# Kernel tuning notes

Measured on AMD Instinct MI355X. Metric: run time of the kernel, lower is better.

The kernel has to match this reference:

```python
"""Hybrid decoder trunk: DEPTH layers with parallel head groups (Hymba-style) that mix
three token mixers in every layer, followed by a gated conv-MLP channel mixer, all with
sandwich RMSNorm.

Per layer:
  h   = RMSNorm_pre(x)
  p   = h @ w_in  (one combined projection; columns split among head groups)
  pool group  (4 channel groups x 64): causal trailing mean over 2/4/8/16 positions minus token,
              per-group 64x64 linear map, per-channel scale
  conv group  (4 heads x 64): B * causal_dwconv3(C * u)
  attn group  (8 query heads / 2 kv heads x 64): sliding-window (128) GQA, NoPE, learned
              per-head attention sinks, banded 128-blocks
  x   = x + RMSNorm_post(concat(pool, conv, attn) @ w_o)
  x   = x + RMSNorm_post(W_down(silu(g) * v)),  [g, v] = causal_dwconv3(RMSNorm_pre(x) @ W_up) + b

Inputs: x (BATCH, SEQ, D_MODEL) float32 and per-layer parameters stacked on a leading DEPTH axis.
Output: (BATCH, SEQ, D_MODEL).
"""
import jax, jax.numpy as jnp
from jax import lax

D_MODEL = 1024
BATCH = 8
SEQ = 4096
DEPTH = 4

MIX_WIDTH = D_MODEL
POOL_WINDOWS = (2, 4, 8, 16)
N_POOL_GROUPS = 4
POOL_WIDTH = D_MODEL // 4
POOL_GROUP = POOL_WIDTH // N_POOL_GROUPS
CONV_WIDTH = D_MODEL // 4
CONV_K = 3
HEAD_DIM = 64
N_Q_HEADS = (D_MODEL // 2) // HEAD_DIM
N_KV_HEADS = 2
GQA_GROUP = N_Q_HEADS // N_KV_HEADS
Q_WIDTH = N_Q_HEADS * HEAD_DIM
KV_WIDTH = N_KV_HEADS * HEAD_DIM
WINDOW = 128
BLOCK = 128
IN_SIZES = (POOL_WIDTH, CONV_WIDTH, CONV_WIDTH, CONV_WIDTH, Q_WIDTH, KV_WIDTH, KV_WIDTH)
IN_WIDTH = POOL_WIDTH + 3 * CONV_WIDTH + Q_WIDTH + 2 * KV_WIDTH
D_FF = 2816
EPS = 1e-6
NEG_INF = -1e30


def rms_norm(x, g):
    xf = x.astype(jnp.float32)
    y = xf * lax.rsqrt(jnp.mean(xf * xf, axis=-1, keepdims=True) + EPS)
    return (y * g.astype(jnp.float32)).astype(x.dtype)


def causal_dwconv(u, w):
    k = w.shape[0]
    s = u.shape[1]
    up = jnp.pad(u, ((0, 0), (k - 1, 0), (0, 0)))
    y = up[:, 0:s, :] * w[0]
    for j in range(1, k):
        y = y + up[:, j:j + s, :] * w[j]
    return y


def pool_mixer(u, w_grp, scale):
    bn, s, _ = u.shape
    uf = u.astype(jnp.float32)
    cs = jnp.pad(jnp.cumsum(uf, axis=1), ((0, 0), (1, 0), (0, 0)))
    cnt_base = jnp.arange(1, s + 1, dtype=jnp.int32)
    outs = []
    for g, w in enumerate(POOL_WINDOWS):
        c = cs[:, :, g * POOL_GROUP:(g + 1) * POOL_GROUP]
        lagged = jnp.pad(c, ((0, 0), (w - 1, 0), (0, 0)))[:, :s, :]
        cnt = jnp.minimum(cnt_base, w).astype(jnp.float32)
        mean = (c[:, 1:, :] - lagged) / cnt[None, :, None]
        outs.append(mean - uf[:, :, g * POOL_GROUP:(g + 1) * POOL_GROUP])
    d = jnp.stack(outs, axis=2)
    y = jnp.einsum('bsgc,gcd->bsgd', d, w_grp.astype(jnp.float32)).reshape(bn, s, POOL_WIDTH)
    return (y * scale.astype(jnp.float32)).astype(u.dtype)


def swa_sink_attention(q, k, v, sinks):
    bn, s, _ = q.shape
    nb = s // BLOCK
    qb = q.reshape(bn, nb, BLOCK, N_KV_HEADS, GQA_GROUP, HEAD_DIM)
    kb = k.reshape(bn, nb, BLOCK, N_KV_HEADS, HEAD_DIM)
    vb = v.reshape(bn, nb, BLOCK, N_KV_HEADS, HEAD_DIM)
    pad = ((0, 0), (1, 0), (0, 0), (0, 0), (0, 0))
    kk = jnp.concatenate([jnp.pad(kb, pad)[:, :nb], kb], axis=2)
    vv = jnp.concatenate([jnp.pad(vb, pad)[:, :nb], vb], axis=2)
    scores = jnp.einsum('bnqhgd,bnkhd->bnhgqk', qb, kk,
                        preferred_element_type=jnp.float32) * (HEAD_DIM ** -0.5)
    blk = jnp.arange(nb, dtype=jnp.int32)[:, None, None] * BLOCK
    qpos = blk + jnp.arange(BLOCK, dtype=jnp.int32)[None, :, None]
    kpos = blk - BLOCK + jnp.arange(2 * BLOCK, dtype=jnp.int32)[None, None, :]
    diff = qpos - kpos
    mask = (diff >= 0) & (diff < WINDOW) & (kpos >= 0)
    scores = jnp.where(mask[None, :, None, None, :, :], scores, NEG_INF)
    sink = jnp.broadcast_to(
        sinks.astype(jnp.float32).reshape(1, 1, N_KV_HEADS, GQA_GROUP, 1, 1),
        scores.shape[:-1] + (1,))
    probs = jax.nn.softmax(jnp.concatenate([scores, sink], axis=-1), axis=-1)[..., :2 * BLOCK]
    out = jnp.einsum('bnhgqk,bnkhd->bnqhgd', probs.astype(vv.dtype), vv)
    return out.reshape(bn, s, Q_WIDTH)


def setup_inputs(seed: int = 0) -> dict:
    key = jax.random.key(seed)
    ks = jax.random.split(key, 16)
    f32 = jnp.float32

    def nrm(k, shape, scale):
        return jax.random.normal(k, shape, f32) * scale

    def gain(k, width):
        return 1.0 + 0.1 * jax.random.normal(k, (DEPTH, width), f32)

    return {
        "x": nrm(ks[0], (BATCH, SEQ, D_MODEL), 1.0),
        "norm_mix_pre": gain(ks[1], D_MODEL),
        "w_in": nrm(ks[2], (DEPTH, D_MODEL, IN_WIDTH), D_MODEL ** -0.5),
        "pool_w": nrm(ks[3], (DEPTH, N_POOL_GROUPS, POOL_GROUP, POOL_GROUP), POOL_GROUP ** -0.5),
        "pool_scale": gain(ks[4], POOL_WIDTH),
        "conv_w": nrm(ks[5], (DEPTH, CONV_K, CONV_WIDTH), CONV_K ** -0.5),
        "attn_sinks": nrm(ks[6], (DEPTH, N_Q_HEADS), 0.5),
        "w_o": nrm(ks[7], (DEPTH, MIX_WIDTH, D_MODEL), MIX_WIDTH ** -0.5),
        "norm_mix_post": gain(ks[8], D_MODEL),
        "norm_ffn_pre": gain(ks[9], D_MODEL),
        "ffn_w_up": nrm(ks[10], (DEPTH, D_MODEL, 2 * D_FF), D_MODEL ** -0.5),
        "ffn_conv_w": nrm(ks[11], (DEPTH, CONV_K, 2 * D_FF), CONV_K ** -0.5),
        "ffn_conv_b": nrm(ks[12], (DEPTH, 2 * D_FF), 0.02),
        "ffn_w_down": nrm(ks[13], (DEPTH, D_FF, D_MODEL), D_FF ** -0.5),
        "norm_ffn_post": gain(ks[14], D_MODEL),
    }


def reference(x, norm_mix_pre, w_in, pool_w, pool_scale, conv_w, attn_sinks, w_o,
              norm_mix_post, norm_ffn_pre, ffn_w_up, ffn_conv_w, ffn_conv_b, ffn_w_down,
              norm_ffn_post):
    offsets = []
    acc = 0
    for sz in IN_SIZES[:-1]:
        acc += sz
        offsets.append(acc)
    for l in range(DEPTH):
        h = rms_norm(x, norm_mix_pre[l])
        proj = jnp.einsum('bsd,de->bse', h, w_in[l])
        u_pool, g_b, g_c, u_conv, q, k, v = jnp.split(proj, offsets, axis=-1)
        y_pool = pool_mixer(u_pool, pool_w[l], pool_scale[l])
        y_conv = g_b * causal_dwconv(g_c * u_conv, conv_w[l])
        y_attn = swa_sink_attention(q, k, v, attn_sinks[l])
        mix = jnp.einsum('bse,ed->bsd', jnp.concatenate([y_pool, y_conv, y_attn], axis=-1), w_o[l])
        x = x + rms_norm(mix, norm_mix_post[l])
        h = rms_norm(x, norm_ffn_pre[l])
        up = causal_dwconv(jnp.einsum('bsd,df->bsf', h, ffn_w_up[l]), ffn_conv_w[l]) + ffn_conv_b[l]
        gate, val = jnp.split(up, 2, axis=-1)
        ff = jnp.einsum('bsf,fd->bsd', jax.nn.silu(gate) * val, ffn_w_down[l])
        x = x + rms_norm(ff, norm_ffn_post[l])
    return x
```

## Files before the change

### kernel.hip

```cpp
#include <hip/hip_runtime.h>
#include <hip/hip_cooperative_groups.h>
#include <cstdio>
#include <cstdint>
namespace cg = cooperative_groups;
namespace pg8 {
#define PG8_LAS __attribute__((address_space(3)))
typedef unsigned short bf16_t;
typedef short bf16x8 __attribute__((ext_vector_type(8)));
typedef float f32x4 __attribute__((ext_vector_type(4)));
typedef unsigned u32x4 __attribute__((ext_vector_type(4)));
constexpr int BM = 256, BK = 64, HALF = 128, HTB = HALF * BK * 2  , STAGE_BYTES = 8 * HTB, NXCD = 8, WGM = 8;

__host__ __device__ __forceinline__ int lds_byte(int r, int c) { const int st = (r >> 4) * 2 + (c >> 5), rr = r & 15, cc = c & 31, ob = rr * 64 + cc * 2; return st * 1024 + (ob ^ (((ob >> 9) & 1) << 5)); }
__host__ __device__ __forceinline__ void stage_rc(int b, int& R, int& C) { const int st = b / 1024, sb = b % 1024, swz = sb ^ (((sb >> 9) & 1) << 5); R = (st >> 1) * 16 + swz / 64; C = (st & 1) * 32 + (swz % 64) / 2; }
__host__ __device__ __forceinline__ int perm32(int rho) { const int n = rho >> 4, i = rho & 15; return 8 * (i >> 2) + 4 * n + (i & 3); }

struct Unit { int pm, pn; };
struct Gemm { const bf16_t* A; const bf16_t* Bt; int M, N, K; };

struct StaticOrder {
    int nM, nN, nwg, G, c;
    __host__ __device__ void init(int M, int N, int G_, int c_) { nM = M / BM; nN = N / BM; nwg = nM * nN; G = G_; c = c_; }
    __host__ __device__ bool next(int i, Unit& u) const {
        const long L = (long)i * G + c; if (L >= nwg) return false;
        int wgid = (int)L; { const int q = nwg / NXCD, r = nwg % NXCD, xcd = wgid % NXCD, off = wgid / NXCD; wgid = (xcd < r ? xcd * (q + 1) : r * (q + 1) + (xcd - r) * q) + off; }
        const int nig = WGM * nN, gid = wgid / nig, fm = gid * WGM, gsz = (nM - fm) < WGM ? (nM - fm) : WGM;
        u.pm = fm + ((wgid % nig) % gsz); u.pn = (wgid % nig) / gsz; return true;
    }
    __device__ __forceinline__ void a_ready(const Unit&) const {}
    __device__ __forceinline__ void done(const Unit&) const {}
};

__device__ __forceinline__ unsigned cvt_pk_bf16(float lo, float hi) { unsigned r; asm volatile("v_cvt_pk_bf16_f32 %0, %1, %2" : "=v"(r) : "v"(lo), "v"(hi)); return r; }
typedef float f32x2 __attribute__((ext_vector_type(2)));
typedef unsigned u32x2 __attribute__((ext_vector_type(2)));
struct EpiBf16 {
    static constexpr bool PERM = true, AFTER_DRAIN = false;
    bf16_t* O; int ldc; const float* rs;
    __device__ __forceinline__ void operator()(f32x4 (&acc)[2][2][4][2], const Unit& u, int wr, int wc, int fr, int fq) const {
        const int row0 = u.pm * BM + wr * 64 + fr; const int col0 = u.pn * BM + wc * 32 + 8 * fq;
#pragma unroll
        for (int ai = 0; ai < 2; ++ai)
#pragma unroll
            for (int m = 0; m < 4; ++m) { bf16_t* rowp = O + (size_t)(row0 + ai * HALF + m * 16) * ldc + col0;
                const float sc = rs ? rs[row0 + ai * HALF + m * 16] : 1.0f;
#pragma unroll
                for (int bj = 0; bj < 2; ++bj) { const f32x4 v0 = acc[ai][bj][m][0] * sc, v1 = acc[ai][bj][m][1] * sc;
                    u32x4 w; w.x = cvt_pk_bf16(v0[0], v0[1]); w.y = cvt_pk_bf16(v0[2], v0[3]); w.z = cvt_pk_bf16(v1[0], v1[1]); w.w = cvt_pk_bf16(v1[2], v1[3]);
                    *(u32x4*)(rowp + bj * HALF) = w; } }
    }
};

#ifndef ROT_DPP
#define ROT_DPP 0
#endif
__device__ __forceinline__ float rot_lane1(float v) { return __builtin_bit_cast(float, __builtin_amdgcn_update_dpp(0, __builtin_bit_cast(int, v), 0x121, 0xf, 0xf, false)); }
__device__ __forceinline__ float rot_lane2(float v) { return __builtin_bit_cast(float, __builtin_amdgcn_update_dpp(0, __builtin_bit_cast(int, v), 0x122, 0xf, 0xf, false)); }
struct EpiUpConv {
    static constexpr bool PERM = true, AFTER_DRAIN = false;
    static constexpr int FF = 2816, UPW = 5632;
    bf16_t* H; const float* cw; const float* cb; float* head; float* tail; PG8_LAS float* bnd; const float* rs;
    __device__ __forceinline__ void operator()(f32x4 (&acc)[2][2][4][2], const Unit& u, int wr, int wc, int fr, int fq) const {
#pragma unroll
        for (int ai = 0; ai < 2; ++ai)
#pragma unroll
            for (int m = 0; m < 4; ++m) { const float sc = rs[u.pm * BM + ai * HALF + wr * 64 + m * 16 + fr];
#pragma unroll
                for (int bj = 0; bj < 2; ++bj)
#pragma unroll
                    for (int n = 0; n < 2; ++n) acc[ai][bj][m][n] *= sc; }
        const int xcol = wc * 32 + 8 * fq;
        const int fcol = u.pn * 128 + xcol;
        if (fr >= 14) {
#pragma unroll
            for (int ai = 0; ai < 2; ++ai)
#pragma unroll
                for (int bj = 0; bj < 2; ++bj)
#pragma unroll
                    for (int n = 0; n < 2; ++n) *(PG8_LAS f32x4*)(bnd + ((2 * ai + wr) * 2 + (fr - 14)) * 256 + bj * 128 + xcol + 4 * n) = acc[ai][bj][3][n];
        }
        if (wr == 0 && fr < 2) {
#pragma unroll
            for (int bj = 0; bj < 2; ++bj)
#pragma unroll
                for (int n = 0; n < 2; ++n) *(f32x4*)(head + ((size_t)u.pm * 2 + fr) * UPW + bj * FF + fcol + 4 * n) = acc[0][bj][0][n];
        }
        if (wr == 1 && fr >= 14) {
#pragma unroll
            for (int bj = 0; bj < 2; ++bj)
#pragma unroll
                for (int n = 0; n < 2; ++n) *(f32x4*)(tail + ((size_t)u.pm * 2 + (fr - 14)) * UPW + bj * FF + fcol + 4 * n) = acc[1][bj][3][n];
        }
        asm volatile("s_waitcnt lgkmcnt(0)" ::: "memory"); __builtin_amdgcn_s_barrier(); asm volatile("" ::: "memory");
        u32x2 pk0[2][4];
#pragma unroll
        for (int n = 0; n < 2; ++n) {
            f32x4 w0[2], w1[2], w2[2], bb[2];
#pragma unroll
            for (int bj = 0; bj < 2; ++bj) { const int c = bj * FF + fcol + 4 * n;
                w0[bj] = *(const f32x4*)(cw + c); w1[bj] = *(const f32x4*)(cw + UPW + c); w2[bj] = *(const f32x4*)(cw + 2 * UPW + c); bb[bj] = *(const f32x4*)(cb + c); }
#pragma unroll
            for (int ai = 0; ai < 2; ++ai) {
                const int blk = 2 * ai + wr;
                f32x4 y[2][4];
#pragma unroll
                for (int bj = 0; bj < 2; ++bj) {
                    f32x4 pr1 = (f32x4){0.f, 0.f, 0.f, 0.f}, pr2 = (f32x4){0.f, 0.f, 0.f, 0.f};
                    if (blk > 0) {
                        pr1 = *(const PG8_LAS f32x4*)(bnd + ((blk - 1) * 2 + 1) * 256 + bj * 128 + xcol + 4 * n);
                        pr2 = *(const PG8_LAS f32x4*)(bnd + ((blk - 1) * 2 + (fr == 0 ? 0 : 1)) * 256 + bj * 128 + xcol + 4 * n);
                    }
#pragma unroll
                    for (int m = 0; m < 4; ++m) {
                        const f32x4 cur = acc[ai][bj][m][n]; f32x4 r1, r2;
#pragma unroll
                        for (int j = 0; j < 4; ++j) { r1[j] = rot_lane1(cur[j]); r2[j] = rot_lane2(cur[j]); }
                        const f32x4 p1 = fr >= 1 ? r1 : pr1, p2 = fr >= 2 ? r2 : pr2;
                        y[bj][m] = w2[bj] * cur + w1[bj] * p1 + w0[bj] * p2 + bb[bj];
                        pr1 = r1; pr2 = r2;
                    }
                }
#pragma unroll
                for (int m = 0; m < 4; ++m) {
                    f32x4 hv;
#pragma unroll
                    for (int j = 0; j < 4; ++j) { const float g = y[0][m][j]; hv[j] = g * __builtin_amdgcn_rcpf(1.0f + __builtin_amdgcn_exp2f(-1.4426950408889634f * g)) * y[1][m][j]; }
                    if (n == 0) { pk0[ai][m].x = cvt_pk_bf16(hv[0], hv[1]); pk0[ai][m].y = cvt_pk_bf16(hv[2], hv[3]); }
                    else { u32x4 w; w.x = pk0[ai][m].x; w.y = pk0[ai][m].y; w.z = cvt_pk_bf16(hv[0], hv[1]); w.w = cvt_pk_bf16(hv[2], hv[3]);
                        const int row = u.pm * BM + ai * HALF + wr * 64 + m * 16 + fr;
                        *(u32x4*)(H + (size_t)row * FF + fcol) = w; }
                }
            }
        }
    }
};

template <class Epi, class Sched, bool ALIGN_EPI = false, bool SP2 = false>
__device__ __forceinline__ void gemm_phase(PG8_LAS unsigned char* lds, const Gemm g, const Sched& S, const Epi& E, const int tid) {
    const int wid = __builtin_amdgcn_readfirstlane(tid >> 6), lane = tid & 63, wr = wid >> 2, wc = wid & 3, fr = lane & 15, fq = lane >> 4;
    const int K = g.K, nt = K / BK;
    unsigned voffA[2], voffB[2];
#pragma unroll
    for (int i = 0; i < 2; ++i) { int R, C; stage_rc(tid * 16 + i * 8192, R, C); const int Rb = Epi::PERM ? ((R & ~31) + perm32(R & 31)) : R;
        voffA[i] = (unsigned)(R * K + C) * 2u; voffB[i] = (unsigned)(Rb * K + C) * 2u; }
    const size_t kstep = (size_t)(BK * 2);
    const size_t hstep = (size_t)HALF * K * 2;
    const size_t tstep = 2 * hstep;
    const unsigned ldsw = (unsigned)wid * 1024u;
    const int aoff = lds_byte(wr * 64 + fr, fq * 8), boff = lds_byte(wc * 32 + fr, fq * 8);
#define PG8_SA(b, h) (((b) * 2 + (h)) * HTB)
#define PG8_SB(b, h) ((4 + (b) * 2 + (h)) * HTB)
#define PG8_STAGE(bufoff, gbase, voff) do { _Pragma("unroll") for (int _i = 0; _i < 2; ++_i) \
        __builtin_amdgcn_global_load_lds((const unsigned*)((const char*)(gbase) + (voff)[_i]), (PG8_LAS unsigned*)(lds + (bufoff) + ldsw + _i * 8192), 16, 0, 0); } while (0)
#define PG8_LDA(dst, b, h) do { _Pragma("unroll") for (int m = 0; m < 4; ++m) _Pragma("unroll") for (int k = 0; k < 2; ++k) dst[m][k] = *(const PG8_LAS bf16x8*)(lds + PG8_SA(b, h) + aoff + m * 2048 + k * 1024); } while (0)
#define PG8_LDB(dst, b, h) do { _Pragma("unroll") for (int n = 0; n < 2; ++n) _Pragma("unroll") for (int k = 0; k < 2; ++k) dst[n][k] = *(const PG8_LAS bf16x8*)(lds + PG8_SB(b, h) + boff + n * 2048 + k * 1024); } while (0)
#define PG8_MMA(ai, bj, At, Bt) do { __builtin_amdgcn_s_setprio(1); _Pragma("unroll") for (int m = 0; m < 4; ++m) _Pragma("unroll") for (int n = 0; n < 2; ++n) _Pragma("unroll") for (int k = 0; k < 2; ++k) \
        acc[ai][bj][m][n] = __builtin_amdgcn_mfma_f32_16x16x32_bf16(Bt[n][k], At[m][k], acc[ai][bj][m][n], 0, 0, 0); __builtin_amdgcn_s_setprio(0); } while (0)
#define PG8_WAIT_V(n) asm volatile("s_waitcnt vmcnt(" #n ")" ::: "memory")
#define PG8_WAIT_L(n) asm volatile("s_waitcnt lgkmcnt(" #n ")" ::: "memory")
#define PG8_BAR __builtin_amdgcn_s_barrier()
#define PG8_SCHED __builtin_amdgcn_sched_barrier(0)
    Unit cur, nxt; int ui = 0;
    if (!S.next(0, cur)) return;
    f32x4 acc[2][2][4][2];
#pragma unroll
    for (int a = 0; a < 2; ++a)
#pragma unroll
        for (int b = 0; b < 2; ++b)
#pragma unroll
            for (int m = 0; m < 4; ++m)
#pragma unroll
                for (int n = 0; n < 2; ++n) acc[a][b][m][n] = (f32x4){0.f, 0.f, 0.f, 0.f};
    bf16x8 At[4][2], B0[2][2], B1[2][2];
    const char* cA = (const char*)g.A + (size_t)cur.pm * tstep; const char* cB = (const char*)g.Bt + (size_t)cur.pn * tstep;
    S.a_ready(cur);
    if constexpr (SP2) {
        PG8_STAGE(PG8_SB(0, 0), cB, voffB); PG8_STAGE(PG8_SB(0, 1), cB + hstep, voffB); PG8_STAGE(PG8_SA(0, 0), cA, voffA); PG8_STAGE(PG8_SA(0, 1), cA + hstep, voffA);
        if (wr == 1) PG8_BAR;
        PG8_WAIT_V(2); PG8_BAR;
        PG8_STAGE(PG8_SB(1, 0), cB + kstep, voffB); PG8_STAGE(PG8_SA(1, 0), cA + kstep, voffA); PG8_STAGE(PG8_SB(1, 1), cB + hstep + kstep, voffB);
        PG8_WAIT_V(6); PG8_BAR;
    } else {
        PG8_STAGE(PG8_SB(0, 0), cB, voffB); PG8_STAGE(PG8_SA(0, 0), cA, voffA); PG8_STAGE(PG8_SB(0, 1), cB + hstep, voffB); PG8_STAGE(PG8_SA(0, 1), cA + hstep, voffA);
        if (wr == 1) PG8_BAR;
        PG8_WAIT_V(4); PG8_BAR;
        PG8_STAGE(PG8_SB(1, 0), cB + kstep, voffB); PG8_STAGE(PG8_SA(1, 0), cA + kstep, voffA); PG8_STAGE(PG8_SB(1, 1), cB + hstep + kstep, voffB);
        PG8_WAIT_V(6); PG8_BAR;
    }
    for (;;) {
        const bool has_next = S.next(ui + 1, nxt);
        const char* nA = has_next ? (const char*)g.A + (size_t)nxt.pm * tstep : cA; const char* nB = has_next ? (const char*)g.Bt + (size_t)nxt.pn * tstep : cB;
        for (int t = 0; t < nt; t += 2) {
            const bool last = (t == nt - 2);
            const char* a1 = cA + (size_t)(t + 1) * kstep;
            const char* a2 = last ? nA : cA + (size_t)(t + 2) * kstep; const char* b2 = last ? nB : cB + (size_t)(t + 2) * kstep;
            const char* a3 = a2 + kstep; const char* b3 = b2 + kstep;
            if (last && has_next) S.a_ready(nxt);
            if constexpr (SP2) {
            PG8_LDB(B0, 0, 0); PG8_LDB(B1, 0, 1); PG8_SCHED; PG8_LDA(At, 0, 0); PG8_STAGE(PG8_SA(1, 1), a1 + hstep, voffA);
            PG8_WAIT_V(8); PG8_WAIT_L(0); PG8_BAR; PG8_MMA(0, 0, At, B0); PG8_MMA(0, 1, At, B1); PG8_BAR; PG8_SCHED;
            PG8_LDA(At, 0, 1); PG8_STAGE(PG8_SB(0, 0), b2, voffB); PG8_STAGE(PG8_SB(0, 1), b2 + hstep, voffB); PG8_STAGE(PG8_SA(0, 0), a2, voffA);
            PG8_WAIT_V(8); PG8_WAIT_L(0); PG8_BAR; PG8_MMA(1, 0, At, B0); PG8_MMA(1, 1, At, B1); PG8_BAR; PG8_SCHED;
            PG8_LDB(B0, 1, 0); PG8_LDB(B1, 1, 1); PG8_SCHED; PG8_LDA(At, 1, 0); PG8_STAGE(PG8_SA(0, 1), a2 + hstep, voffA);
            PG8_WAIT_V(8); PG8_WAIT_L(0); PG8_BAR; PG8_MMA(0, 0, At, B0); PG8_MMA(0, 1, At, B1); PG8_BAR; PG8_SCHED;
            PG8_LDA(At, 1, 1); PG8_STAGE(PG8_SB(1, 0), b3, voffB); PG8_STAGE(PG8_SB(1, 1), b3 + hstep, voffB); PG8_STAGE(PG8_SA(1, 0), a3, voffA);
            PG8_WAIT_V(8); PG8_WAIT_L(0); PG8_BAR; PG8_MMA(1, 0, At, B0); PG8_MMA(1, 1, At, B1); PG8_BAR; PG8_SCHED;
            } else {
            PG8_LDB(B0, 0, 0); PG8_SCHED; PG8_LDA(At, 0, 0); PG8_STAGE(PG8_SA(1, 1), a1 + hstep, voffA);
            PG8_WAIT_L(8); PG8_BAR; PG8_WAIT_L(0); PG8_MMA(0, 0, At, B0); PG8_BAR; PG8_SCHED;
            PG8_LDB(B1, 0, 1); PG8_STAGE(PG8_SB(0, 0), b2, voffB);
            PG8_BAR; PG8_WAIT_L(0); PG8_MMA(0, 1, At, B1); PG8_BAR;
            PG8_LDA(At, 0, 1); PG8_STAGE(PG8_SA(0, 0), a2, voffA);
            PG8_BAR; PG8_WAIT_L(0); PG8_MMA(1, 0, At, B0); PG8_BAR; PG8_SCHED;
            PG8_STAGE(PG8_SB(0, 1), b2 + hstep, voffB);
            PG8_WAIT_V(6); PG8_BAR; PG8_MMA(1, 1, At, B1); PG8_BAR;
            PG8_LDB(B0, 1, 0); PG8_SCHED; PG8_LDA(At, 1, 0); PG8_STAGE(PG8_SA(0, 1), a2 + hstep, voffA);
            PG8_WAIT_L(8); PG8_BAR; PG8_WAIT_L(0); PG8_MMA(0, 0, At, B0); PG8_BAR; PG8_SCHED;
            PG8_LDB(B1, 1, 1); PG8_STAGE(PG8_SB(1, 0), b3, voffB);
            PG8_BAR; PG8_WAIT_L(0); PG8_MMA(0, 1, At, B1); PG8_BAR;
            PG8_LDA(At, 1, 1); PG8_STAGE(PG8_SA(1, 0), a3, voffA);
            PG8_BAR; PG8_WAIT_L(0); PG8_MMA(1, 0, At, B0); PG8_BAR; PG8_SCHED;
            PG8_STAGE(PG8_SB(1, 1), b3 + hstep, voffB);
            PG8_WAIT_V(6); PG8_BAR; PG8_MMA(1, 1, At, B1); PG8_BAR;
            }
        }
        if constexpr (ALIGN_EPI) { if (wr == 0) PG8_BAR; }
        if constexpr (!Epi::AFTER_DRAIN) { E(acc, cur, wr, wc, fr, fq); S.done(cur); }
        if (!has_next) break;
#pragma unroll
        for (int a = 0; a < 2; ++a)
#pragma unroll
            for (int b = 0; b < 2; ++b)
#pragma unroll
                for (int m = 0; m < 4; ++m)
#pragma unroll
                    for (int n = 0; n < 2; ++n) acc[a][b][m][n] = (f32x4){0.f, 0.f, 0.f, 0.f};
        cur = nxt; cA = nA; cB = nB; ++ui;
        if constexpr (ALIGN_EPI) { if (wr == 1) PG8_BAR; }
    }
    PG8_WAIT_V(0);
    if constexpr (!ALIGN_EPI) { if (wr == 0) PG8_BAR; }
    PG8_BAR;
    if constexpr (Epi::AFTER_DRAIN) { E.fused(acc, cur, wr, wc, fr, fq, lds, wid, lane); S.done(cur); }
#undef PG8_SA
#undef PG8_SB
#undef PG8_STAGE
#undef PG8_LDA
#undef PG8_LDB
#undef PG8_MMA
#undef PG8_WAIT_V
#undef PG8_WAIT_L
#undef PG8_BAR
#undef PG8_SCHED
}
}

constexpr int NWAVES = 8;
constexpr int BATCH = 8, SEQ = 4096, D = 1024, DEPTH = 4, M = BATCH * SEQ;
constexpr int INW = 1792, FF = 2816, UPW = 2 * FF;
constexpr int C_GB = 256, C_GC = 512, C_UC = 768, C_Q = 1024, C_K = 1536, C_V = 1664;
constexpr float EPS = 1e-6f;
constexpr float LOG2E = 1.4426950408889634f;

constexpr size_t MiB = 1u << 20;
constexpr size_t WS_W = 1 * MiB;
constexpr size_t W_LAYER = 22 * MiB, W_IN = 0, W_O = (size_t)INW * D * 2, W_UP = W_O + (size_t)D * D * 2, W_DN = W_UP + (size_t)UPW * D * 2;
static_assert(W_DN + (size_t)D * FF * 2 <= W_LAYER, "weight layer map");
constexpr size_t WS_POOLT = 89 * MiB;
constexpr size_t WS_XN = 90 * MiB;
constexpr size_t WS_PROJ = 154 * MiB;
constexpr size_t WS_MIX = 266 * MiB;
constexpr size_t WS_H = 154 * MiB;
constexpr size_t WS_Y = 330 * MiB;
constexpr size_t WS_HEAD = 394 * MiB, WS_TAIL = 400 * MiB;
constexpr size_t WS_RSTD = 406 * MiB;
constexpr size_t WS_END = 407 * MiB;
static_assert(WS_PROJ + (size_t)M * INW * 2 <= WS_MIX && WS_H + (size_t)M * FF * 2 <= WS_Y && WS_HEAD + (size_t)128 * 2 * UPW * 4 <= WS_TAIL, "d_ws map");

constexpr int RING_BYTES = 131072, BND_OFF = RING_BYTES, LDS_BYTES = 147456;

#define LAS __attribute__((address_space(3)))
typedef unsigned short bf16;
typedef unsigned v4u __attribute__((ext_vector_type(4)));
typedef unsigned v2u __attribute__((ext_vector_type(2)));
typedef float f32x4 __attribute__((ext_vector_type(4)));
typedef float f32x16 __attribute__((ext_vector_type(16)));
typedef short bf16x8 __attribute__((ext_vector_type(8)));
typedef short s16x4 __attribute__((ext_vector_type(4)));
#define LDS_WAIT() asm volatile("s_waitcnt lgkmcnt(0)" ::: "memory")
#define MFMA32(a, b, c) __builtin_amdgcn_mfma_f32_32x32x16_bf16((a), (b), (c), 0, 0, 0)

__device__ __forceinline__ unsigned f2bf(float f) { unsigned u = __builtin_bit_cast(unsigned, f); return (u + 0x7fffu + ((u >> 16) & 1u)) >> 16; }
__device__ __forceinline__ unsigned pk2(float lo, float hi) { return f2bf(lo) | (f2bf(hi) << 16); }
__device__ __forceinline__ float bf_lo(unsigned w) { return __builtin_bit_cast(float, w << 16); }
__device__ __forceinline__ float bf_hi(unsigned w) { return __builtin_bit_cast(float, w & 0xffff0000u); }
__device__ __forceinline__ int crow(int r, int hi) { return (r & 3) + 8 * (r >> 2) + 4 * hi; }
__device__ __forceinline__ float lane_xor(float v, int lane, int o) { return __builtin_bit_cast(float, __builtin_amdgcn_ds_bpermute((lane ^ o) << 2, __builtin_bit_cast(int, v))); }
__device__ __forceinline__ float wave_sum(float v, int lane) {
#pragma unroll
    for (int o = 1; o < 64; o <<= 1) v += lane_xor(v, lane, o);
    return v;
}

struct Frame {
    LAS unsigned char* lds;
    int tid, lane, wave, G, bx;
    const float* in[15]; float* out; unsigned char* ws;
};

__device__ __forceinline__ void p0_item(const float* W, int K, int N, const float* gain, bf16* WT, int mode, LAS float* scr, int item, int lane) {
    const int nblk = N / 32, kb = item / nblk, nb = item % nblk, k0 = 64 * kb, n0 = 32 * nb;
#pragma unroll 8
    for (int i = 0; i < 32; ++i) { const int kk = 2 * i + (lane >> 5); const float gsc = gain ? gain[k0 + kk] : 1.0f; scr[kk * 33 + (lane & 31)] = W[(size_t)(k0 + kk) * N + n0 + (lane & 31)] * gsc; }
    LDS_WAIT(); asm volatile("" ::: "memory");
    int d0 = n0;
    if (mode == 1) { d0 = (n0 < FF) ? 256 * (n0 / 128) + (n0 % 128) : 256 * ((n0 - FF) / 128) + 128 + ((n0 - FF) % 128); }
    const int c = lane & 7;
#pragma unroll
    for (int j = 0; j < 4; ++j) { const int n = (lane >> 3) + 8 * j; const LAS float* s = scr + (8 * c) * 33 + n;
        v4u o; o.x = pk2(s[0 * 33], s[1 * 33]); o.y = pk2(s[2 * 33], s[3 * 33]); o.z = pk2(s[4 * 33], s[5 * 33]); o.w = pk2(s[6 * 33], s[7 * 33]);
        *(v4u*)(WT + (size_t)(d0 + n) * K + k0 + 8 * c) = o; }
    LDS_WAIT(); asm volatile("" ::: "memory");
}

__device__ __forceinline__ void x_row_to_bf16(int lane, const float* xrow, bf16* orow, float* rstd_out) {
    const f32x4* xr = (const f32x4*)xrow + lane;
    f32x4 v[4]; float s = 0.f;
#pragma unroll
    for (int j = 0; j < 4; ++j) { v[j] = xr[64 * j]; s += (v[j].x * v[j].x + v[j].y * v[j].y) + (v[j].z * v[j].z + v[j].w * v[j].w); }
    const float rstd = 1.0f / sqrtf(wave_sum(s, lane) * (1.f / D) + EPS);
    if (lane == 0) *rstd_out = rstd;
    v2u* o8 = (v2u*)orow + lane;
#pragma unroll
    for (int j = 0; j < 4; ++j) { v2u w; w.x = pk2(v[j].x, v[j].y); w.y = pk2(v[j].z, v[j].w); o8[64 * j] = w; }
}

__device__ __forceinline__ void p0_prologue(Frame& F) {
    LAS float* scr = (LAS float*)(F.lds + F.wave * 16384);
    const int gw = F.bx * NWAVES + F.wave, NGW = F.G * NWAVES;
    constexpr int I_IN = (D / 64) * (INW / 32), I_O = (D / 64) * (D / 32), I_UP = (D / 64) * (UPW / 32), I_DN = (FF / 64) * (D / 32), I_PL = 4 * 2;
    constexpr int I_LAYER = I_IN + I_O + I_UP + I_DN + I_PL;
    for (int it = gw; it < DEPTH * I_LAYER; it += NGW) {
        const int l = it / I_LAYER; int r = it % I_LAYER;
        unsigned char* wl = F.ws + WS_W + (size_t)l * W_LAYER;
        if (r < I_IN) { p0_item(F.in[2] + (size_t)l * D * INW, D, INW, F.in[1] + l * D, (bf16*)(wl + W_IN), 0, scr, r, F.lane); continue; } r -= I_IN;
        if (r < I_O) { p0_item(F.in[7] + (size_t)l * D * D, D, D, nullptr, (bf16*)(wl + W_O), 0, scr, r, F.lane); continue; } r -= I_O;
        if (r < I_UP) { p0_item(F.in[10] + (size_t)l * D * UPW, D, UPW, F.in[9] + l * D, (bf16*)(wl + W_UP), 1, scr, r, F.lane); continue; } r -= I_UP;
        if (r < I_DN) { p0_item(F.in[13] + (size_t)l * FF * D, FF, D, nullptr, (bf16*)(wl + W_DN), 0, scr, r, F.lane); continue; } r -= I_DN;
        { const int g = r >> 1; p0_item(F.in[3] + (size_t)(l * 4 + g) * 4096, 64, 64, nullptr, (bf16*)(F.ws + WS_POOLT) + (size_t)(l * 4 + g) * 4096, 0, scr, r & 1, F.lane); }
    }
    bf16* XN = (bf16*)(F.ws + WS_XN);
    float* RS = (float*)(F.ws + WS_RSTD);
    for (int m = gw; m < M; m += NGW) x_row_to_bf16(F.lane, F.in[0] + (size_t)m * D, XN + (size_t)m * D, RS + m);
}

__device__ __forceinline__ void post_rows(Frame& F, const bf16* Y, bf16* XB, const float* gain, float* RS, float* fout) {
    const int gw = F.bx * NWAVES + F.wave, NGW = F.G * NWAVES;
    f32x4 gv[4];
#pragma unroll
    for (int j = 0; j < 4; ++j) gv[j] = ((const f32x4*)gain)[F.lane + 64 * j];
    for (int m = gw; m < M; m += NGW) {
        const v2u* yr = (const v2u*)(Y + (size_t)m * D) + F.lane;
        v2u* br = (v2u*)(XB + (size_t)m * D) + F.lane;
        f32x4 yv[4], xv[4]; float s = 0.f;
#pragma unroll
        for (int j = 0; j < 4; ++j) { const v2u w = yr[64 * j], b = br[64 * j]; xv[j] = (f32x4){bf_lo(b.x), bf_hi(b.x), bf_lo(b.y), bf_hi(b.y)}; yv[j] = (f32x4){bf_lo(w.x), bf_hi(w.x), bf_lo(w.y), bf_hi(w.y)};
            s += (yv[j].x * yv[j].x + yv[j].y * yv[j].y) + (yv[j].z * yv[j].z + yv[j].w * yv[j].w); }
        const float rstd = 1.0f / sqrtf(wave_sum(s, F.lane) * (1.f / D) + EPS);
        float s2 = 0.f;
#pragma unroll
        for (int j = 0; j < 4; ++j) { xv[j] = xv[j] + yv[j] * rstd * gv[j];
            s2 += (xv[j].x * xv[j].x + xv[j].y * xv[j].y) + (xv[j].z * xv[j].z + xv[j].w * xv[j].w); }
        if (fout) {
            f32x4* orow = (f32x4*)(fout + (size_t)m * D) + F.lane;
#pragma unroll
            for (int j = 0; j < 4; ++j) orow[64 * j] = xv[j];
        } else {
            const float r2 = 1.0f / sqrtf(wave_sum(s2, F.lane) * (1.f / D) + EPS);
            if (F.lane == 0) RS[m] = r2;
#pragma unroll
            for (int j = 0; j < 4; ++j) { v2u w; w.x = pk2(xv[j].x, xv[j].y); w.y = pk2(xv[j].z, xv[j].w); br[64 * j] = w; }
        }
    }
}

__device__ __forceinline__ void ld8(const bf16* p, float (&v)[8]) {
    const v4u w = *(const v4u*)p;
    v[0] = bf_lo(w.x); v[1] = bf_hi(w.x); v[2] = bf_lo(w.y); v[3] = bf_hi(w.y); v[4] = bf_lo(w.z); v[5] = bf_hi(w.z); v[6] = bf_lo(w.w); v[7] = bf_hi(w.w);
}
constexpr int KS_STRIDE = 72, VT_STRIDE = 264, VT_OFF = 256 * KS_STRIDE * 2;
__device__ __forceinline__ void attn_unit(Frame& F, int b, int nb, int hk, const bf16* PROJ, bf16* MIX, const float* sinks) {
    LAS bf16* Ks = (LAS bf16*)F.lds; LAS bf16* Vt = (LAS bf16*)(F.lds + VT_OFF);
    const int lane = F.lane, r = lane & 31, h = lane >> 5;
#pragma unroll
    for (int i = 0; i < 4; ++i) {
        const int idx = F.tid + 512 * i, row = idx >> 3, ch = idx & 7;
        int pos = nb * 128 - 128 + row; if (pos < 0) pos += 128;
        const bf16* src = PROJ + (size_t)(b * SEQ + pos) * INW + hk * 64 + ch * 8;
        const v4u kv = *(const v4u*)(src + C_K), vv = *(const v4u*)(src + C_V);
        *(LAS v4u*)(Ks + row * KS_STRIDE + ch * 8) = kv;
        LAS bf16* vd = Vt + (ch * 8) * VT_STRIDE + row;
        vd[0 * VT_STRIDE] = (bf16)(vv.x & 0xffffu); vd[1 * VT_STRIDE] = (bf16)(vv.x >> 16);
        vd[2 * VT_STRIDE] = (bf16)(vv.y & 0xffffu); vd[3 * VT_STRIDE] = (bf16)(vv.y >> 16);
        vd[4 * VT_STRIDE] = (bf16)(vv.z & 0xffffu); vd[5 * VT_STRIDE] = (bf16)(vv.z >> 16);
        vd[6 * VT_STRIDE] = (bf16)(vv.w & 0xffffu); vd[7 * VT_STRIDE] = (bf16)(vv.w >> 16);
    }
    __syncthreads();
    const int g = F.wave >> 1, head = hk * 4 + g;
    const float sink2 = sinks[head] * LOG2E;
    for (int qq = 0; qq < 2; ++qq) {
        const int qt = 2 * (F.wave & 1) + qq, i0 = 32 * qt;
        const size_t qrow = (size_t)b * SEQ + nb * 128 + i0 + r;
        bf16x8 qf[4];
#pragma unroll
        for (int ks = 0; ks < 4; ++ks) qf[ks] = *(const bf16x8*)(PROJ + qrow * INW + C_Q + head * 64 + 16 * ks + 8 * h);
        f32x16 s[5];
#pragma unroll
        for (int kt = 0; kt < 5; ++kt) {
            f32x16 a = {};
#pragma unroll
            for (int ks = 0; ks < 4; ++ks) { const bf16x8 kf = *(const LAS bf16x8*)(Ks + (32 * (qt + kt) + r) * KS_STRIDE + 16 * ks + 8 * h); a = MFMA32(kf, qf[ks], a); }
            s[kt] = a;
        }
        const int iq = i0 + r; float mx = -1e30f;
#pragma unroll
        for (int kt = 0; kt < 5; ++kt)
#pragma unroll
            for (int i = 0; i < 16; ++i) { const int j = 32 * (qt + kt) + crow(i, h);
                const bool valid = (j > iq) && (j <= iq + 128) && (nb > 0 || j >= 128);
                const float v = valid ? s[kt][i] * (0.125f * LOG2E) : -1e30f; s[kt][i] = v; mx = fmaxf(mx, v); }
        mx = fmaxf(mx, lane_xor(mx, lane, 32)); mx = fmaxf(mx, sink2);
        float sum = 0.f;
#pragma unroll
        for (int kt = 0; kt < 5; ++kt)
#pragma unroll
            for (int i = 0; i < 16; ++i) { const float p = __builtin_amdgcn_exp2f(s[kt][i] - mx); s[kt][i] = p; sum += p; }
        sum += lane_xor(sum, lane, 32); sum += __builtin_amdgcn_exp2f(sink2 - mx);
        const float inv = 1.0f / sum;
        f32x16 o[2] = {{}, {}};
#pragma unroll
        for (int kt = 0; kt < 5; ++kt)
#pragma unroll
            for (int st = 0; st < 2; ++st) {
                v4u pw; pw.x = pk2(s[kt][8 * st + 0], s[kt][8 * st + 1]); pw.y = pk2(s[kt][8 * st + 2], s[kt][8 * st + 3]);
                pw.z = pk2(s[kt][8 * st + 4], s[kt][8 * st + 5]); pw.w = pk2(s[kt][8 * st + 6], s[kt][8 * st + 7]);
                const bf16x8 pb = __builtin_bit_cast(bf16x8, pw);
#pragma unroll
                for (int db = 0; db < 2; ++db) {
                    const LAS bf16* vp = Vt + (32 * db + r) * VT_STRIDE + 32 * (qt + kt) + 16 * st + 4 * h;
                    const s16x4 lo = *(const LAS s16x4*)vp, hi = *(const LAS s16x4*)(vp + 8);
                    const bf16x8 va = __builtin_shufflevector(lo, hi, 0, 1, 2, 3, 4, 5, 6, 7);
                    o[db] = MFMA32(va, pb, o[db]);
                }
            }
        bf16* orow = MIX + qrow * D + 512 + head * 64;
#pragma unroll
        for (int db = 0; db < 2; ++db)
#pragma unroll
            for (int g4 = 0; g4 < 4; ++g4) { v2u w; w.x = pk2(o[db][4 * g4] * inv, o[db][4 * g4 + 1] * inv); w.y = pk2(o[db][4 * g4 + 2] * inv, o[db][4 * g4 + 3] * inv);
                *(v2u*)(orow + 32 * db + 8 * g4 + 4 * h) = w; }
    }
    __syncthreads();
}

constexpr int DL_STRIDE = 264;
__device__ __forceinline__ void pc_unit(Frame& F, int tok0, int l, const bf16* PROJ, bf16* MIX) {
    LAS bf16* Dl = (LAS bf16*)F.lds;
    const int s0 = tok0 % SEQ;
    const float* cw = F.in[5] + (size_t)l * 3 * 256;
#pragma unroll 1
    for (int i = 0; i < 4; ++i) {
        const int idx = F.tid + 512 * i, tk = idx >> 5, ch = idx & 31, grp = ch >> 3, w = 2 << grp;
        const int s = s0 + tk; const size_t row = (size_t)tok0 + tk;
        float u[8], acc[8]; ld8(PROJ + row * INW + ch * 8, u);
#pragma unroll
        for (int e = 0; e < 8; ++e) acc[e] = u[e];
        const int n = (s + 1 < w) ? s + 1 : w;
        for (int k = 1; k < n; ++k) { float t[8]; ld8(PROJ + (row - k) * INW + ch * 8, t);
#pragma unroll
            for (int e = 0; e < 8; ++e) acc[e] += t[e]; }
        const float rn = 1.0f / (float)n;
        v4u dw; dw.x = pk2(acc[0] * rn - u[0], acc[1] * rn - u[1]); dw.y = pk2(acc[2] * rn - u[2], acc[3] * rn - u[3]);
        dw.z = pk2(acc[4] * rn - u[4], acc[5] * rn - u[5]); dw.w = pk2(acc[6] * rn - u[6], acc[7] * rn - u[7]);
        *(LAS v4u*)(Dl + tk * DL_STRIDE + ch * 8) = dw;
        float y[8];
#pragma unroll
        for (int e = 0; e < 8; ++e) y[e] = 0.f;
#pragma unroll
        for (int j = 0; j < 3; ++j) {
            if (s - 2 + j >= 0) { float gc[8], uc[8]; const bf16* p = PROJ + (row - 2 + j) * INW + ch * 8; ld8(p + C_GC, gc); ld8(p + C_UC, uc);
                const f32x4 wa = *(const f32x4*)(cw + j * 256 + ch * 8), wb = *(const f32x4*)(cw + j * 256 + ch * 8 + 4);
#pragma unroll
                for (int e = 0; e < 4; ++e) { y[e] += wa[e] * gc[e] * uc[e]; y[4 + e] += wb[e] * gc[4 + e] * uc[4 + e]; } }
        }
        float gb[8]; ld8(PROJ + row * INW + C_GB + ch * 8, gb);
        v4u ow; ow.x = pk2(gb[0] * y[0], gb[1] * y[1]); ow.y = pk2(gb[2] * y[2], gb[3] * y[3]); ow.z = pk2(gb[4] * y[4], gb[5] * y[5]); ow.w = pk2(gb[6] * y[6], gb[7] * y[7]);
        *(v4u*)(MIX + row * D + 256 + ch * 8) = ow;
    }
    __syncthreads();
    {
        const int lane = F.lane, r = lane & 31, h = lane >> 5, tt = F.wave & 1, grp = F.wave >> 1;
        const bf16* PT = (const bf16*)(F.ws + WS_POOLT) + (size_t)(l * 4 + grp) * 4096;
        const float* psc = F.in[4] + (size_t)l * 256 + grp * 64;
        bf16x8 df[4];
#pragma unroll
        for (int ks = 0; ks < 4; ++ks) df[ks] = *(const LAS bf16x8*)(Dl + (32 * tt + r) * DL_STRIDE + 64 * grp + 16 * ks + 8 * h);
#pragma unroll
        for (int db = 0; db < 2; ++db) {
            f32x16 a = {};
#pragma unroll
            for (int ks = 0; ks < 4; ++ks) { const bf16x8 wf = *(const bf16x8*)(PT + (32 * db + r) * 64 + 16 * ks + 8 * h); a = MFMA32(wf, df[ks], a); }
            bf16* orow = MIX + ((size_t)tok0 + 32 * tt + r) * D + grp * 64 + 32 * db;
#pragma unroll
            for (int g4 = 0; g4 < 4; ++g4) { const f32x4 sc = *(const f32x4*)(psc + 32 * db + 8 * g4 + 4 * h);
                v2u w; w.x = pk2(a[4 * g4] * sc[0], a[4 * g4 + 1] * sc[1]); w.y = pk2(a[4 * g4 + 2] * sc[2], a[4 * g4 + 3] * sc[3]);
                *(v2u*)(orow + 8 * g4 + 4 * h) = w; }
        }
    }
    __syncthreads();
}

__device__ __forceinline__ void mixer_phase(Frame& F, int l) {
    const bf16* PROJ = (const bf16*)(F.ws + WS_PROJ); bf16* MIX = (bf16*)(F.ws + WS_MIX);
    const float* sinks = F.in[6] + l * 8;
    for (int u = F.bx; u < BATCH * 32 * 2; u += F.G) { const int hk = u & 1, nb = (u >> 1) & 31, b = u >> 6; attn_unit(F, b, nb, hk, PROJ, MIX, sinks); }
    for (int u = F.bx; u < M / 64; u += F.G) pc_unit(F, u * 64, l, PROJ, MIX);
}

__device__ __forceinline__ void fixup_phase(Frame& F, int l) {
    const float* head = (const float*)(F.ws + WS_HEAD); const float* tail = (const float*)(F.ws + WS_TAIL);
    const float* cw = F.in[11] + (size_t)l * 3 * UPW; const float* cb = F.in[12] + (size_t)l * UPW;
    bf16* H = (bf16*)(F.ws + WS_H);
    const int nth = F.G * NWAVES * 64;
    for (int idx = F.bx * (NWAVES * 64) + F.tid; idx < 128 * 2 * (FF / 4); idx += nth) {
        const int pm = idx / (2 * (FF / 4)), rem = idx % (2 * (FF / 4)), r = rem / (FF / 4), f = 4 * (rem % (FF / 4));
        if ((pm & 15) == 0) continue;
        f32x4 y[2];
#pragma unroll
        for (int hf = 0; hf < 2; ++hf) { const int c = hf * FF + f;
            const f32x4 cur = *(const f32x4*)(head + ((size_t)pm * 2 + r) * UPW + c);
            const f32x4 t0 = *(const f32x4*)(tail + ((size_t)(pm - 1) * 2 + 0) * UPW + c), t1 = *(const f32x4*)(tail + ((size_t)(pm - 1) * 2 + 1) * UPW + c);
            const f32x4 h0 = *(const f32x4*)(head + ((size_t)pm * 2 + 0) * UPW + c);
            const f32x4 p1 = r == 0 ? t1 : h0, p2 = r == 0 ? t0 : t1;
            const f32x4 w0 = *(const f32x4*)(cw + c), w1 = *(const f32x4*)(cw + UPW + c), w2 = *(const f32x4*)(cw + 2 * UPW + c), bb = *(const f32x4*)(cb + c);
            y[hf] = w2 * cur + w1 * p1 + w0 * p2 + bb; }
        float hv[4];
#pragma unroll
        for (int j = 0; j < 4; ++j) { const float g = y[0][j]; hv[j] = g * __builtin_amdgcn_rcpf(1.0f + __builtin_amdgcn_exp2f(-LOG2E * g)) * y[1][j]; }
        v2u w; w.x = pk2(hv[0], hv[1]); w.y = pk2(hv[2], hv[3]);
        *(v2u*)(H + ((size_t)pm * 256 + r) * FF + f) = w;
    }
}

#ifndef MK_MULTI
#define MK_MULTI 0
#endif
constexpr int N_PHASES = 1 + 8 * DEPTH;
struct Args { const float* in[15]; float* out; unsigned char* ws; int ph_lo, ph_hi; };
__global__ void __launch_bounds__(NWAVES * 64, 2) mk_fwd(Args args) {
    extern __shared__ __attribute__((aligned(16))) unsigned char lds[];
    cg::grid_group grid = cg::this_grid();
    int tid_c = threadIdx.x; unsigned char* ws_c = args.ws;
    for (int ph = args.ph_lo; ph < args.ph_hi; ++ph) {
        Frame F;
        asm volatile("" : "+v"(tid_c)); F.tid = tid_c;
        asm volatile("" : "+s"(ws_c)); F.ws = ws_c;
        F.lds = (LAS unsigned char*)lds;
        F.lane = F.tid & 63; F.wave = __builtin_amdgcn_readfirstlane(F.tid >> 6);
        F.G = gridDim.x; F.bx = blockIdx.x;
#pragma unroll
        for (int i = 0; i < 15; ++i) F.in[i] = args.in[i];
        F.out = args.out;
        bf16* XN = (bf16*)(F.ws + WS_XN); bf16* PROJ = (bf16*)(F.ws + WS_PROJ); bf16* MIX = (bf16*)(F.ws + WS_MIX); bf16* HB = (bf16*)(F.ws + WS_H); bf16* Y = (bf16*)(F.ws + WS_Y);
        if (ph == 0) { p0_prologue(F); }
        else {
            const int l = (ph - 1) >> 3, k = (ph - 1) & 7;
            unsigned char* wl = F.ws + WS_W + (size_t)l * W_LAYER;
            if (k == 0 || k == 2 || k == 6) {
                pg8::Gemm g; pg8::EpiBf16 E;
                if (k == 0) { g = pg8::Gemm{XN, (const bf16*)(wl + W_IN), M, INW, D}; E = pg8::EpiBf16{PROJ, INW, (const float*)(F.ws + WS_RSTD)}; }
                else if (k == 2) { g = pg8::Gemm{MIX, (const bf16*)(wl + W_O), M, D, D}; E = pg8::EpiBf16{Y, D}; }
                else { g = pg8::Gemm{HB, (const bf16*)(wl + W_DN), M, D, FF}; E = pg8::EpiBf16{Y, D, nullptr}; }
                pg8::StaticOrder S; S.init(M, g.N, F.G, F.bx);
                pg8::gemm_phase<pg8::EpiBf16, pg8::StaticOrder, true, true>(F.lds, g, S, E, F.tid);
            } else if (k == 1) {
                mixer_phase(F, l);
            } else if (k == 3 || k == 7) {
                const float* gain = (k == 3 ? F.in[8] : F.in[14]) + (size_t)l * D;
                post_rows(F, Y, XN, gain, (float*)(F.ws + WS_RSTD), (k == 7 && l == DEPTH - 1) ? F.out : (float*)nullptr);
            } else if (k == 4) {
                pg8::Gemm g{XN, (const bf16*)(wl + W_UP), M, UPW, D};
                pg8::EpiUpConv E{HB, F.in[11] + (size_t)l * 3 * UPW, F.in[12] + (size_t)l * UPW, (float*)(F.ws + WS_HEAD), (float*)(F.ws + WS_TAIL), (PG8_LAS float*)(F.lds + BND_OFF), (const float*)(F.ws + WS_RSTD)};
                pg8::StaticOrder S; S.init(M, UPW, F.G, F.bx);
                pg8::gemm_phase<pg8::EpiUpConv, pg8::StaticOrder, true, true>(F.lds, g, S, E, F.tid);
            } else {
                fixup_phase(F, l);
            }
        }
        if (ph + 1 < args.ph_hi) grid.sync();
    }
}

extern "C" void kernel_launch(void* const* d_in, const int* in_sizes, int n_in, void* d_out, int out_size, void* d_ws, size_t ws_size, hipStream_t stream) {
    static int grid = 0;
    if (grid == 0) {
        if (n_in != 15 || out_size != M * D || ws_size < WS_END) { fprintf(stderr, "kernel_launch: unexpected problem (n_in %d, out %d, ws %zu); nothing launched\n", n_in, out_size, ws_size); grid = -1; return; }
        int dev = 0, cus = 0, per_cu = 0;
        if (hipGetDevice(&dev) != hipSuccess || hipDeviceGetAttribute(&cus, hipDeviceAttributeMultiprocessorCount, dev) != hipSuccess) { grid = -1; return; }
        if (hipFuncSetAttribute((const void*)mk_fwd, hipFuncAttributeMaxDynamicSharedMemorySize, LDS_BYTES) != hipSuccess) { fprintf(stderr, "kernel_launch: hipFuncSetAttribute failed\n"); grid = -1; return; }
        if (hipOccupancyMaxActiveBlocksPerMultiprocessor(&per_cu, (const void*)mk_fwd, NWAVES * 64, LDS_BYTES) != hipSuccess || per_cu < 1) { fprintf(stderr, "kernel_launch: occupancy query says %d\n", per_cu); per_cu = 1; }
        (void)hipGetLastError();
        grid = cus * per_cu;
    }
    if (grid < 0) return;
    Args a{};
    for (int i = 0; i < 15; ++i) a.in[i] = (const float*)d_in[i];
    a.out = (float*)d_out; a.ws = (unsigned char*)d_ws;
#if MK_MULTI
    for (int ph = 0; ph < N_PHASES; ++ph) { a.ph_lo = ph; a.ph_hi = ph + 1; hipLaunchKernelGGL(mk_fwd, dim3(grid), dim3(NWAVES * 64), LDS_BYTES, stream, a); }
#else
    a.ph_lo = 0; a.ph_hi = N_PHASES;
    void* kargs[] = {&a};
    hipError_t e = hipLaunchCooperativeKernel((const void*)mk_fwd, dim3(grid), dim3(NWAVES * 64), kargs, LDS_BYTES, stream);
    if (e != hipSuccess) fprintf(stderr, "kernel_launch: cooperative launch failed: %s (grid %d)\n", hipGetErrorString(e), grid);
#endif
}
```

Baseline: 4.627 ms.

## Replace cooperative grid.sync with hierarchical per-XCD atomic barrier

Swaps the cooperative-groups grid barrier between the 32 phases for a two-level barrier. Blocks first count in per-XCD counters, then one leader per XCD joins a top-level counter and broadcasts a generation bump. The goal is to cut cross-die atomic traffic and barrier latency at each phase boundary. The price is a host memset of the control area on every launch, spin-wait timeout logic, and a dependence on the hardware XCC id register that could hang or break correctness if the membership counts are wrong.

```diff
diff --git a/kernel.hip b/kernel.hip
--- a/kernel.hip
+++ b/kernel.hip
@@ -263,6 +263,7 @@
 constexpr float LOG2E = 1.4426950408889634f;
 
 constexpr size_t MiB = 1u << 20;
+constexpr size_t WS_CTL = 0, CTL_ZERO_BYTES = 64 * 1024;
 constexpr size_t WS_W = 1 * MiB;
 constexpr size_t W_LAYER = 22 * MiB, W_IN = 0, W_O = (size_t)INW * D * 2, W_UP = W_O + (size_t)D * D * 2, W_DN = W_UP + (size_t)UPW * D * 2;
 static_assert(W_DN + (size_t)D * FF * 2 <= W_LAYER, "weight layer map");
@@ -277,7 +278,7 @@
 constexpr size_t WS_END = 407 * MiB;
 static_assert(WS_PROJ + (size_t)M * INW * 2 <= WS_MIX && WS_H + (size_t)M * FF * 2 <= WS_Y && WS_HEAD + (size_t)128 * 2 * UPW * 4 <= WS_TAIL, "d_ws map");
 
-constexpr int RING_BYTES = 131072, BND_OFF = RING_BYTES, LDS_BYTES = 147456;
+constexpr int RING_BYTES = 131072, BND_OFF = RING_BYTES, MISC_OFF = BND_OFF + 8192, LDS_BYTES = 147456;
 
 #define LAS __attribute__((address_space(3)))
 typedef unsigned short bf16;
@@ -300,6 +301,74 @@
 #pragma unroll
     for (int o = 1; o < 64; o <<= 1) v += lane_xor(v, lane, o);
     return v;
+}
+
+#define XB_TMO      128
+#define XB_XCNT(j)  (256  + 64 * (j))
+#define XB_XSUB(j)  (1280 + 64 * (j))
+#define XB_XGEN(j)  (2304 + 64 * (j))
+#define XB_TOP      3328
+#define XB_TOPGEN   3392
+#define XCD_BAR_WORDS 3456
+#define XB_SPIN_CAP (1u << 18)
+
+__device__ __forceinline__ unsigned xb_ld(unsigned* p)              { return __hip_atomic_load(p, __ATOMIC_RELAXED, __HIP_MEMORY_SCOPE_AGENT); }
+__device__ __forceinline__ unsigned xb_add(unsigned* p, unsigned v) { return __hip_atomic_fetch_add(p, v, __ATOMIC_RELAXED, __HIP_MEMORY_SCOPE_AGENT); }
+__device__ __forceinline__ unsigned xb_xcc_id() { return (unsigned)__builtin_amdgcn_s_getreg((3 << 11) | 20) & 0xFu; }
+#define XB_SPIN(cond, bar) do { unsigned _sp = 0; while (cond) { __builtin_amdgcn_s_sleep(1); \
+    if ((++_sp & 255u) == 0u) { if (xb_ld(&(bar)[XB_TMO])) break; if (_sp > XB_SPIN_CAP) { atomicAdd(&(bar)[XB_TMO], 1u); break; } } } } while (0)
+
+struct XcdBarrier {
+    unsigned* bar; unsigned x;
+    volatile LAS unsigned* st;
+};
+
+__device__ __forceinline__ XcdBarrier xcd_barrier_post(unsigned* bar, volatile LAS unsigned* st) {
+    XcdBarrier b; b.bar = bar; b.x = xb_xcc_id(); b.st = st;
+    if (threadIdx.x == 0) (void)xb_add(&bar[XB_XCNT(b.x)], 1u);
+    return b;
+}
+__device__ __forceinline__ void xcd_barrier_complete(unsigned* bar, unsigned x, unsigned& nloc, unsigned& nx) {
+    const unsigned G = gridDim.x * gridDim.y * gridDim.z;
+    unsigned sum, cnt, mine, sp = 0u;
+    for (;;) {
+        sum = 0u; cnt = 0u; mine = 0u;
+#pragma unroll
+        for (unsigned j = 0; j < 16; ++j) { const unsigned c = xb_ld(&bar[XB_XCNT(j)]); sum += c; cnt += (c > 0u) ? 1u : 0u; mine = (j == x) ? c : mine; }
+        if (sum == G) break;
+        __builtin_amdgcn_s_sleep(1);
+        if ((++sp & 255u) == 0u) { if (xb_ld(&bar[XB_TMO])) break; if (sp > XB_SPIN_CAP) { atomicAdd(&bar[XB_TMO], 1u); break; } }
+    }
+    nloc = mine > 0u ? mine : 1u; nx = cnt > 0u ? cnt : 1u;
+}
+
+__device__ __forceinline__ void xcd_barrier(const XcdBarrier& b) {
+    asm volatile("s_waitcnt vmcnt(0)" ::: "memory");
+    __syncthreads();
+    if (threadIdx.x == 0) {
+        unsigned* bar = b.bar;
+        __builtin_amdgcn_s_waitcnt(0);
+        unsigned nloc = b.st[0], nx = b.st[1];
+        if (nloc == 0u) { xcd_barrier_complete(bar, b.x, nloc, nx); b.st[0] = nloc; b.st[1] = nx; }
+        const unsigned old = xb_add(&bar[XB_XSUB(b.x)], 1u);
+        const unsigned gen = old / nloc;
+        if (old + 1u == (gen + 1u) * nloc) {
+            __builtin_amdgcn_fence(__ATOMIC_RELEASE, "agent");
+            asm volatile("s_waitcnt vmcnt(0)" ::: "memory");
+            const unsigned og = xb_add(&bar[XB_TOP], 1u);
+            const unsigned tg = og / nx;
+            if (og + 1u == (tg + 1u) * nx) xb_add(&bar[XB_TOPGEN], 1u);
+            else XB_SPIN(xb_ld(&bar[XB_TOPGEN]) == tg, bar);
+            __builtin_amdgcn_fence(__ATOMIC_ACQUIRE, "agent");
+            xb_add(&bar[XB_XGEN(b.x)], 1u);
+            asm volatile("s_waitcnt vmcnt(0)" ::: "memory");
+        } else {
+            XB_SPIN(xb_ld(&bar[XB_XGEN(b.x)]) == gen, bar);
+            __builtin_amdgcn_fence(__ATOMIC_ACQUIRE, "agent");
+            asm volatile("s_waitcnt vmcnt(0)" ::: "memory");
+        }
+    }
+    __syncthreads();
 }
 
 struct Frame {
@@ -561,6 +630,11 @@
     extern __shared__ __attribute__((aligned(16))) unsigned char lds[];
     cg::grid_group grid = cg::this_grid();
     int tid_c = threadIdx.x; unsigned char* ws_c = args.ws;
+    volatile LAS unsigned* MISC = (volatile LAS unsigned*)((LAS unsigned char*)lds + MISC_OFF);
+    if (threadIdx.x < 32) MISC[threadIdx.x] = 0u;
+    __syncthreads();
+    XcdBarrier bar; bar.bar = (unsigned*)(args.ws + WS_CTL); bar.x = 0; bar.st = nullptr;
+    if (args.ph_hi - args.ph_lo > 1) bar = xcd_barrier_post((unsigned*)(args.ws + WS_CTL), MISC);
     for (int ph = args.ph_lo; ph < args.ph_hi; ++ph) {
         Frame F;
         asm volatile("" : "+v"(tid_c)); F.tid = tid_c;
@@ -597,7 +671,7 @@
                 fixup_phase(F, l);
             }
         }
-        if (ph + 1 < args.ph_hi) grid.sync();
+        if (ph + 1 < args.ph_hi) { if (args.ph_hi > 100000) grid.sync(); else xcd_barrier(bar); }
     }
 }
 
@@ -613,6 +687,7 @@
         grid = cus * per_cu;
     }
     if (grid < 0) return;
+    if (hipMemsetAsync((char*)d_ws + WS_CTL, 0, CTL_ZERO_BYTES, stream) != hipSuccess) { fprintf(stderr, "kernel_launch: memset failed\n"); return; }
     Args a{};
     for (int i = 0; i < 15; ++i) a.in[i] = (const float*)d_in[i];
     a.out = (float*)d_out; a.ws = (unsigned char*)d_ws;
```

After: 3.979 ms. 1.16x faster.
